# Kernel optimization log

Measured on AMD Instinct MI355X. Metric: run time of the kernel, lower is better.

The kernel has to match this reference:

```python
"""One chunk-causal hybrid residual layer of a streaming encoder trunk.

x: (BATCH, SEQ, D_MODEL) float32 residual stream; c: (BATCH, D_MODEL) float32 per-sequence
conditioning vector. Returns (BATCH, SEQ, D_MODEL).

Per layer:
  mod = Linear(SiLU(c)) -> shift/scale/gate for the mixer and FFN sub-layers (adaLN)
  h = RMSNorm(x) * (1 + scale_m) + shift_m
  one combined input projection of h, columns partitioned into
    [GLA q | GLA k | GLA v | GLA output gate | GLA low-rank decay | diff q | diff k | diff v | gate_gla | gate_diff]
  branch A: gated linear attention (GLA) with low-rank data-dependent decay, chunk-causal
  branch B: differential attention with QK-norm, NoPE, block-causal chunk mask
  each branch -> D_MODEL, merged by per-channel sigmoid gates, one output projection
  x += gate_m * out
  x += gate_f * SwiGLU(RMSNorm(x) * (1 + scale_f) + shift_f)
"""
import math
import jax
import jax.numpy as jnp
from jax import lax
import numpy as np

D_MODEL = 1024
BATCH = 16
SEQ = 4096
DEPTH = 1

CHUNK = 64
Q_BLOCK = 128
EPS = 1e-6
NEG_INF = -1e30

GLA_HEADS = 4
GLA_HEAD_K = 64
GLA_HEAD_V = 128
GLA_K = GLA_HEADS * GLA_HEAD_K
GLA_V = GLA_HEADS * GLA_HEAD_V
GLA_LOW_RANK = 16
GLA_TAU = 16.0

DIFF_HEADS = 4
DIFF_HEAD_QK = 64
DIFF_HEAD_V = 2 * DIFF_HEAD_QK
DIFF_QK = DIFF_HEADS * 2 * DIFF_HEAD_QK
DIFF_V = DIFF_HEADS * DIFF_HEAD_V

FFN_HIDDEN = ((-(-8 * D_MODEL // 3) + 255) // 256) * 256
N_MOD = 6

IN_SIZES = (GLA_K, GLA_K, GLA_V, GLA_V, GLA_LOW_RANK, DIFF_QK, DIFF_QK, DIFF_V, D_MODEL, D_MODEL)
IN_COLS = sum(IN_SIZES)


def _rmsnorm(x, g):
    xf = x.astype(jnp.float32)
    y = xf * lax.rsqrt(jnp.mean(xf * xf, axis=-1, keepdims=True) + EPS)
    return (y * g.astype(jnp.float32)).astype(x.dtype)


def _split_heads(t, n_heads):
    b, s, w = t.shape
    return t.reshape(b, s, n_heads, w // n_heads).transpose(0, 2, 1, 3)


def _merge_heads(t):
    b, h, s, d = t.shape
    return t.transpose(0, 2, 1, 3).reshape(b, s, h * d)


def _gla_chunked(q, k, v, log_alpha):
    """Chunk-causal gated linear attention.
    q, k, log_alpha: (B, H, S, Dk); v: (B, H, S, Dv) -> (B, H, S, Dv).
    Earlier chunks reach frame t through the recurrent state S_t = diag(alpha_t) S_{t-1} + k_t^T v_t.
    Inside a chunk every frame reads every frame, weighted by the product of the
    per-channel decays lying between the two positions (either direction).
    """
    b, h, s, dk = q.shape
    dv = v.shape[-1]
    n = s // CHUNK
    f32 = jnp.float32
    qf = q.astype(f32).reshape(b, h, n, CHUNK, dk)
    kf = k.astype(f32).reshape(b, h, n, CHUNK, dk)
    vf = v.astype(f32).reshape(b, h, n, CHUNK, dv)
    cum = jnp.cumsum(log_alpha.astype(f32).reshape(b, h, n, CHUNK, dk), axis=3)
    cum_last = cum[:, :, :, -1:, :]
    q_fwd = qf * jnp.exp(cum)
    k_fwd = kf * jnp.exp(-cum)
    q_bwd = qf * jnp.exp(-cum)
    k_bwd = kf * jnp.exp(cum)
    pos = jnp.arange(CHUNK)
    lower = pos[:, None] >= pos[None, :]
    a_intra = jnp.where(lower,
                        jnp.einsum('bhnld,bhnmd->bhnlm', q_fwd, k_fwd),
                        jnp.einsum('bhnld,bhnmd->bhnlm', q_bwd, k_bwd))
    o_intra = jnp.einsum('bhnlm,bhnmv->bhnlv', a_intra, vf)
    chunk_kv = jnp.einsum('bhnld,bhnlv->bhndv', kf * jnp.exp(cum_last - cum), vf)
    chunk_decay = jnp.exp(cum_last[:, :, :, 0, :])

    def step(state, inp):
        kv_c, dec_c = inp
        return dec_c[..., None] * state + kv_c, state

    _, states = lax.scan(step, jnp.zeros((b, h, dk, dv), f32),
                         (jnp.moveaxis(chunk_kv, 2, 0), jnp.moveaxis(chunk_decay, 2, 0)))
    states = jnp.moveaxis(states, 0, 2)
    o_inter = jnp.einsum('bhnld,bhndv->bhnlv', q_fwd, states)
    return (o_intra + o_inter).reshape(b, h, s, dv).astype(v.dtype)


def _diff_attention(q, k, v, lam):
    """Differential attention with block-causal chunk mask, swept over query blocks.
    q, k: (B, H, S, 2, Dh) (already QK-normed); v: (B, H, S, Dv) -> (B, H, S, Dv).
    """
    b, h, s, _, dh = q.shape
    n_blk = s // Q_BLOCK
    scale = dh ** -0.5
    key_chunk = jnp.arange(s) // CHUNK
    q_blocks = jnp.moveaxis(q.reshape(b, h, n_blk, Q_BLOCK, 2, dh), 2, 0)

    def one_block(args):
        q_blk, blk = args
        q_chunk = (blk * Q_BLOCK + jnp.arange(Q_BLOCK)) // CHUNK
        visible = key_chunk[None, :] <= q_chunk[:, None]
        scores = jnp.einsum('bhqmd,bhkmd->bhmqk', q_blk, k).astype(jnp.float32) * scale
        probs = jax.nn.softmax(jnp.where(visible, scores, NEG_INF), axis=-1)
        weights = probs[:, :, 0] - lam * probs[:, :, 1]
        return jnp.einsum('bhqk,bhkd->bhqd', weights.astype(v.dtype), v)

    out = lax.map(one_block, (q_blocks, jnp.arange(n_blk)))
    return jnp.moveaxis(out, 0, 2).reshape(b, h, s, v.shape[-1])


def setup_inputs(seed: int = 0) -> dict:
    key = jax.random.key(seed)
    ks = jax.random.split(key, 24)
    f32 = jnp.float32
    nrm = lambda k, shape, s: jax.random.normal(k, shape, f32) * s
    gain = lambda k, shape: 1.0 + 0.01 * jax.random.normal(k, shape, f32)
    return {
        "x": nrm(ks[0], (BATCH, SEQ, D_MODEL), 1.0),
        "c": nrm(ks[1], (BATCH, D_MODEL), 1.0),
        "w_ada": nrm(ks[2], (DEPTH, D_MODEL, N_MOD * D_MODEL), 0.5 * D_MODEL ** -0.5),
        "b_ada": nrm(ks[3], (DEPTH, N_MOD * D_MODEL), 0.01),
        "g_mix": gain(ks[4], (DEPTH, D_MODEL)),
        "w_in": nrm(ks[5], (DEPTH, D_MODEL, IN_COLS), D_MODEL ** -0.5),
        "w_alpha_up": nrm(ks[6], (DEPTH, GLA_LOW_RANK, GLA_K), GLA_LOW_RANK ** -0.5),
        "b_alpha": nrm(ks[7], (DEPTH, GLA_K), 0.1),
        "g_gla_out": gain(ks[8], (DEPTH, GLA_HEAD_V)),
        "g_diff_q": gain(ks[9], (DEPTH, DIFF_HEAD_QK)),
        "g_diff_k": gain(ks[10], (DEPTH, DIFF_HEAD_QK)),
        "lambda_q1": nrm(ks[11], (DEPTH, DIFF_HEAD_QK), 0.1),
        "lambda_k1": nrm(ks[12], (DEPTH, DIFF_HEAD_QK), 0.1),
        "lambda_q2": nrm(ks[13], (DEPTH, DIFF_HEAD_QK), 0.1),
        "lambda_k2": nrm(ks[14], (DEPTH, DIFF_HEAD_QK), 0.1),
        "g_diff_out": gain(ks[15], (DEPTH, DIFF_HEAD_V)),
        "w_br_gla": nrm(ks[16], (DEPTH, GLA_V, D_MODEL), GLA_V ** -0.5),
        "w_br_diff": nrm(ks[17], (DEPTH, DIFF_V, D_MODEL), DIFF_V ** -0.5),
        "w_out": nrm(ks[18], (DEPTH, D_MODEL, D_MODEL), D_MODEL ** -0.5),
        "g_ffn": gain(ks[19], (DEPTH, D_MODEL)),
        "w_ffn_in": nrm(ks[20], (DEPTH, D_MODEL, 2 * FFN_HIDDEN), D_MODEL ** -0.5),
        "w_ffn_out": nrm(ks[21], (DEPTH, FFN_HIDDEN, D_MODEL), FFN_HIDDEN ** -0.5),
    }


def reference(x, c, w_ada, b_ada, g_mix, w_in, w_alpha_up, b_alpha, g_gla_out,
              g_diff_q, g_diff_k, lambda_q1, lambda_k1, lambda_q2, lambda_k2, g_diff_out,
              w_br_gla, w_br_diff, w_out, g_ffn, w_ffn_in, w_ffn_out):
    b, s, _ = x.shape
    offsets = np.cumsum(IN_SIZES)[:-1].tolist()
    c_act = jax.nn.silu(c)
    for l in range(DEPTH):
        lambda_init = 0.8 - 0.6 * math.exp(-0.3 * l)
        mod = c_act @ w_ada[l] + b_ada[l]
        sh_m, sc_m, gt_m, sh_f, sc_f, gt_f = [m[:, None, :] for m in jnp.split(mod, N_MOD, axis=-1)]

        h = _rmsnorm(x, g_mix[l]) * (1.0 + sc_m) + sh_m
        proj = h @ w_in[l]
        gq, gk, gv, gr, ga, dq, dk, dv, pre_g_gla, pre_g_diff = jnp.split(proj, offsets, axis=-1)

        log_alpha = jax.nn.log_sigmoid((ga @ w_alpha_up[l] + b_alpha[l]).astype(jnp.float32)) / GLA_TAU
        o_gla = _gla_chunked(_split_heads(gq, GLA_HEADS) * (GLA_HEAD_K ** -0.5),
                             _split_heads(gk, GLA_HEADS),
                             _split_heads(gv, GLA_HEADS),
                             _split_heads(log_alpha, GLA_HEADS))
        o_gla = _merge_heads(_rmsnorm(o_gla, g_gla_out[l])) * jax.nn.silu(gr)
        y_gla = o_gla @ w_br_gla[l]

        q = _rmsnorm(dq.reshape(b, s, DIFF_HEADS, 2, DIFF_HEAD_QK), g_diff_q[l]).transpose(0, 2, 1, 3, 4)
        k = _rmsnorm(dk.reshape(b, s, DIFF_HEADS, 2, DIFF_HEAD_QK), g_diff_k[l]).transpose(0, 2, 1, 3, 4)
        v = _split_heads(dv, DIFF_HEADS)
        lam = (jnp.exp(jnp.sum(lambda_q1[l].astype(jnp.float32) * lambda_k1[l].astype(jnp.float32)))
               - jnp.exp(jnp.sum(lambda_q2[l].astype(jnp.float32) * lambda_k2[l].astype(jnp.float32)))
               + lambda_init)
        o_diff = _diff_attention(q, k, v, lam)
        o_diff = _merge_heads(_rmsnorm(o_diff, g_diff_out[l]) * (1.0 - lambda_init))
        y_diff = o_diff @ w_br_diff[l]

        mixed = jax.nn.sigmoid(pre_g_gla) * y_gla + jax.nn.sigmoid(pre_g_diff) * y_diff
        x = x + gt_m * (mixed @ w_out[l])

        h2 = _rmsnorm(x, g_ffn[l]) * (1.0 + sc_f) + sh_f
        gate, up = jnp.split(h2 @ w_ffn_in[l], 2, axis=-1)
        x = x + gt_f * ((jax.nn.silu(gate) * up) @ w_ffn_out[l])
    return x
```

## Files before the change

### kernel.hip

```cpp
#include <hip/hip_runtime.h>
#include <hip/hip_cooperative_groups.h>
#include <cstdio>
#include <cstdint>
namespace cg = cooperative_groups;

#define LAS __attribute__((address_space(3)))
typedef unsigned short bf16_t;
typedef short bf16x8 __attribute__((ext_vector_type(8)));
typedef float f32x4 __attribute__((ext_vector_type(4)));
typedef float f32x16 __attribute__((ext_vector_type(16)));
typedef float f32x2 __attribute__((ext_vector_type(2)));
typedef unsigned u32x4 __attribute__((ext_vector_type(4)));
typedef unsigned u32x2 __attribute__((ext_vector_type(2)));
typedef __bf16 bf16x2_t __attribute__((ext_vector_type(2)));

__device__ __forceinline__ unsigned pk2(float lo, float hi) { f32x2 v = {lo, hi}; bf16x2_t b = __builtin_convertvector(v, bf16x2_t); return __builtin_bit_cast(unsigned, b); }
__device__ __forceinline__ float bf_lo(unsigned u) { return __uint_as_float(u << 16); }
__device__ __forceinline__ float bf_hi(unsigned u) { return __uint_as_float(u & 0xffff0000u); }
__device__ __forceinline__ float bf1(bf16_t u) { return __uint_as_float(((unsigned)u) << 16); }
__device__ __forceinline__ float sigmoidf_(float x) { return __builtin_amdgcn_rcpf(1.0f + __builtin_amdgcn_exp2f(x * -1.4426950408889634f)); }
__device__ __forceinline__ float siluf_(float x) { return x * __builtin_amdgcn_rcpf(1.0f + __builtin_amdgcn_exp2f(x * -1.4426950408889634f)); }
__device__ __forceinline__ int tid_fresh() { int t = threadIdx.x; asm volatile("" : "+v"(t)); return t; }
__device__ __forceinline__ int crow(int r, int hi) { return (r & 3) + 8 * (r >> 2) + 4 * hi; }
__device__ __forceinline__ float wave_sum(float v) {
// ... 83 lines not shown
#define PG8_SA(b, h) (((b) * 2 + (h)) * HTB)
#define PG8_SB(b, h) ((4 + (b) * 2 + (h)) * HTB)
#define PG8_STAGE(bufoff, gbase, voff) do { _Pragma("unroll") for (int _i = 0; _i < 2; ++_i) \
        __builtin_amdgcn_global_load_lds((const unsigned*)((const char*)(gbase) + (voff)[_i]), (LAS unsigned*)(lds + (bufoff) + ldsw + _i * 8192), 16, 0, 0); } while (0)
#define PG8_LDA(dst, b, h) do { _Pragma("unroll") for (int m = 0; m < 4; ++m) _Pragma("unroll") for (int k = 0; k < 2; ++k) dst[m][k] = *(const LAS bf16x8*)(lds + PG8_SA(b, h) + aoff + m * 2048 + k * 1024); } while (0)
#define PG8_LDB(dst, b, h) do { _Pragma("unroll") for (int n = 0; n < 2; ++n) _Pragma("unroll") for (int k = 0; k < 2; ++k) dst[n][k] = *(const LAS bf16x8*)(lds + PG8_SB(b, h) + boff + n * 2048 + k * 1024); } while (0)
#define PG8_MMA(ai, bj, At, Bt) do { __builtin_amdgcn_s_setprio(1); _Pragma("unroll") for (int m = 0; m < 4; ++m) _Pragma("unroll") for (int n = 0; n < 2; ++n) _Pragma("unroll") for (int k = 0; k < 2; ++k) \
        acc[ai][bj][m][n] = __builtin_amdgcn_mfma_f32_16x16x32_bf16(Bt[n][k], At[m][k], acc[ai][bj][m][n], 0, 0, 0); __builtin_amdgcn_s_setprio(0); } while (0)
#define PG8_WAIT_V(n) asm volatile("s_waitcnt vmcnt(" #n ")" ::: "memory")
#define PG8_WAIT_L(n) asm volatile("s_waitcnt lgkmcnt(" #n ")" ::: "memory")
#define PG8_BAR __builtin_amdgcn_s_barrier()
#define PG8_SCHED __builtin_amdgcn_sched_barrier(0)
    Unit cur, nxt; int ui = 0;
    if (!S.next(0, cur)) return;
    f32x4 acc[2][2][4][2];
#pragma unroll
    for (int a = 0; a < 2; ++a)
#pragma unroll
        for (int b = 0; b < 2; ++b)
#pragma unroll
            for (int m = 0; m < 4; ++m)
#pragma unroll
                for (int n = 0; n < 2; ++n) acc[a][b][m][n] = (f32x4){0.f, 0.f, 0.f, 0.f};
    bf16x8 At[4][2], B0[2][2], B1[2][2];
    const char* cA = (const char*)(cur.seg ? g.A1 : g.A0) + (size_t)cur.pm * tstep; const char* cB = (const char*)(cur.seg ? g.B1 : g.B0) + (size_t)cur.pn * tstep;
    if constexpr (SP2) {
        PG8_STAGE(PG8_SB(0, 0), cB, voffB); PG8_STAGE(PG8_SB(0, 1), cB + hstep, voffB); PG8_STAGE(PG8_SA(0, 0), cA, voffA); PG8_STAGE(PG8_SA(0, 1), cA + hstep, voffA);
        if (wr == 1) PG8_BAR;
        PG8_WAIT_V(2); PG8_BAR;
        PG8_STAGE(PG8_SB(1, 0), cB + kstep, voffB); PG8_STAGE(PG8_SA(1, 0), cA + kstep, voffA); PG8_STAGE(PG8_SB(1, 1), cB + hstep + kstep, voffB);
        PG8_WAIT_V(6); PG8_BAR;
    } else {
        PG8_STAGE(PG8_SB(0, 0), cB, voffB); PG8_STAGE(PG8_SA(0, 0), cA, voffA); PG8_STAGE(PG8_SB(0, 1), cB + hstep, voffB); PG8_STAGE(PG8_SA(0, 1), cA + hstep, voffA);
        if (wr == 1) PG8_BAR;
        PG8_WAIT_V(4); PG8_BAR;
        PG8_STAGE(PG8_SB(1, 0), cB + kstep, voffB); PG8_STAGE(PG8_SA(1, 0), cA + kstep, voffA); PG8_STAGE(PG8_SB(1, 1), cB + hstep + kstep, voffB);
        PG8_WAIT_V(6); PG8_BAR;
    }
    for (;;) {
        const bool has_next = S.next(ui + 1, nxt);
        const char* nA = has_next ? (const char*)(nxt.seg ? g.A1 : g.A0) + (size_t)nxt.pm * tstep : cA; const char* nB = has_next ? (const char*)(nxt.seg ? g.B1 : g.B0) + (size_t)nxt.pn * tstep : cB;
        for (int t = 0; t < nt; t += 2) {
            const bool last = (t == nt - 2);
            const char* a1 = cA + (size_t)(t + 1) * kstep;
            const char* a2 = last ? nA : cA + (size_t)(t + 2) * kstep; const char* b2 = last ? nB : cB + (size_t)(t + 2) * kstep;
            const char* a3 = a2 + kstep; const char* b3 = b2 + kstep;
            if constexpr (SP2) {
            PG8_LDB(B0, 0, 0); PG8_LDB(B1, 0, 1); PG8_SCHED; PG8_LDA(At, 0, 0); PG8_STAGE(PG8_SA(1, 1), a1 + hstep, voffA);
            PG8_WAIT_V(8); PG8_WAIT_L(0); PG8_BAR; PG8_MMA(0, 0, At, B0); PG8_MMA(0, 1, At, B1); PG8_BAR; PG8_SCHED;
            PG8_LDA(At, 0, 1); PG8_STAGE(PG8_SB(0, 0), b2, voffB); PG8_STAGE(PG8_SB(0, 1), b2 + hstep, voffB); PG8_STAGE(PG8_SA(0, 0), a2, voffA);
            PG8_WAIT_V(8); PG8_WAIT_L(0); PG8_BAR; PG8_MMA(1, 0, At, B0); PG8_MMA(1, 1, At, B1); PG8_BAR; PG8_SCHED;
            PG8_LDB(B0, 1, 0); PG8_LDB(B1, 1, 1); PG8_SCHED; PG8_LDA(At, 1, 0); PG8_STAGE(PG8_SA(0, 1), a2 + hstep, voffA);
            PG8_WAIT_V(8); PG8_WAIT_L(0); PG8_BAR; PG8_MMA(0, 0, At, B0); PG8_MMA(0, 1, At, B1); PG8_BAR; PG8_SCHED;
            PG8_LDA(At, 1, 1); PG8_STAGE(PG8_SB(1, 0), b3, voffB); PG8_STAGE(PG8_SB(1, 1), b3 + hstep, voffB); PG8_STAGE(PG8_SA(1, 0), a3, voffA);
            PG8_WAIT_V(8); PG8_WAIT_L(0); PG8_BAR; PG8_MMA(1, 0, At, B0); PG8_MMA(1, 1, At, B1); PG8_BAR; PG8_SCHED;
            } else {
            PG8_LDB(B0, 0, 0); PG8_SCHED; PG8_LDA(At, 0, 0); PG8_STAGE(PG8_SA(1, 1), a1 + hstep, voffA);
            PG8_WAIT_L(8); PG8_BAR; PG8_WAIT_L(0); PG8_MMA(0, 0, At, B0); PG8_BAR; PG8_SCHED;
            PG8_LDB(B1, 0, 1); PG8_STAGE(PG8_SB(0, 0), b2, voffB);
            PG8_BAR; PG8_WAIT_L(0); PG8_MMA(0, 1, At, B1); PG8_BAR;
            PG8_LDA(At, 0, 1); PG8_STAGE(PG8_SA(0, 0), a2, voffA);
            PG8_BAR; PG8_WAIT_L(0); PG8_MMA(1, 0, At, B0); PG8_BAR; PG8_SCHED;
            PG8_STAGE(PG8_SB(0, 1), b2 + hstep, voffB);
            PG8_WAIT_V(6); PG8_BAR; PG8_MMA(1, 1, At, B1); PG8_BAR;
            PG8_LDB(B0, 1, 0); PG8_SCHED; PG8_LDA(At, 1, 0); PG8_STAGE(PG8_SA(0, 1), a2 + hstep, voffA);
            PG8_WAIT_L(8); PG8_BAR; PG8_WAIT_L(0); PG8_MMA(0, 0, At, B0); PG8_BAR; PG8_SCHED;
            PG8_LDB(B1, 1, 1); PG8_STAGE(PG8_SB(1, 0), b3, voffB);
            PG8_BAR; PG8_WAIT_L(0); PG8_MMA(0, 1, At, B1); PG8_BAR;
            PG8_LDA(At, 1, 1); PG8_STAGE(PG8_SA(1, 0), a3, voffA);
            PG8_BAR; PG8_WAIT_L(0); PG8_MMA(1, 0, At, B0); PG8_BAR; PG8_SCHED;
            PG8_STAGE(PG8_SB(1, 1), b3 + hstep, voffB);
            PG8_WAIT_V(6); PG8_BAR; PG8_MMA(1, 1, At, B1); PG8_BAR;
            }
        }
        if constexpr (ALIGN_EPI) { if (wr == 0) PG8_BAR; }
        bool keep = false;
        if constexpr (Epi::DUAL) { if (cur.seg == 0) { E.mid(acc, cur, wr, wc, fr, fq); keep = true; } }
        if (!keep) E(acc, cur, wr, wc, fr, fq);
        if (!has_next) break;
        if (!keep) {
#pragma unroll
        for (int a = 0; a < 2; ++a)
#pragma unroll
            for (int b = 0; b < 2; ++b)
#pragma unroll
                for (int m = 0; m < 4; ++m)
#pragma unroll
                    for (int n = 0; n < 2; ++n) acc[a][b][m][n] = (f32x4){0.f, 0.f, 0.f, 0.f};
        }
        cur = nxt; cA = nA; cB = nB; ++ui;
        if constexpr (ALIGN_EPI) { if (wr == 1) PG8_BAR; }
    }
    PG8_WAIT_V(0);
    if constexpr (!ALIGN_EPI) { if (wr == 0) PG8_BAR; }
    PG8_BAR;
#undef PG8_SA
#undef PG8_SB
#undef PG8_STAGE
#undef PG8_LDA
#undef PG8_LDB
#undef PG8_MMA
#undef PG8_WAIT_V
#undef PG8_WAIT_L
#undef PG8_BAR
#undef PG8_SCHED
}

typedef f32x4 AccT[2][2][4][2];

struct EpiInA {
    static constexpr int PERM = 1; static constexpr bool DUAL = false;
    bf16_t *GQ, *GK, *GR, *DQ, *DK, *G1, *G2; float* LA; const float *b_alpha, *gain_q, *gain_k;
    __device__ __forceinline__ void operator()(const AccT& acc, const Unit& u, int wr, int wc, int fr, int fq) const {
        const int pn = u.pn; const int row0 = u.pm * BM + wr * 64 + fr;
        if (pn == 2) {
#pragma unroll
            for (int bj = 0; bj < 2; ++bj) { const int c = bj * HALF + wc * 32 + 8 * fq;
                const f32x4 b0 = *(const f32x4*)(b_alpha + c), b1 = *(const f32x4*)(b_alpha + c + 4);
#pragma unroll
                for (int ai = 0; ai < 2; ++ai)
#pragma unroll
                    for (int m = 0; m < 4; ++m) { float* p = LA + (size_t)(row0 + ai * HALF + m * 16) * 256 + c;
                        f32x4 v0 = acc[ai][bj][m][0] + b0, v1 = acc[ai][bj][m][1] + b1, o0, o1;
#pragma unroll
                        for (int j = 0; j < 4; ++j) { o0[j] = (fminf(v0[j], 0.f) - __logf(1.f + __expf(-fabsf(v0[j])))) * 0.0625f; o1[j] = (fminf(v1[j], 0.f) - __logf(1.f + __expf(-fabsf(v1[j])))) * 0.0625f; }
                        *(f32x4*)p = o0; *(f32x4*)(p + 4) = o1; } }
            return;
        }
        if (pn >= 5 && pn < 9) {
            const bool isq = pn < 7; bf16_t* dst = isq ? DQ : DK; const float* gain = isq ? gain_q : gain_k; const int cb = (isq ? pn - 5 : pn - 7) * 256 + 64 * wc;
            const float osc = isq ? 0.125f * LOG2E : 1.0f;
            f32x4 gv[2][2];
#pragma unroll
            for (int bj = 0; bj < 2; ++bj)
#pragma unroll
                for (int n = 0; n < 2; ++n) gv[bj][n] = *(const f32x4*)(gain + 32 * bj + 8 * fq + 4 * n);
#pragma unroll
            for (int ai = 0; ai < 2; ++ai)
#pragma unroll
                for (int m = 0; m < 4; ++m) { float ss = 0.f;
#pragma unroll
                    for (int bj = 0; bj < 2; ++bj)
#pragma unroll
                        for (int n = 0; n < 2; ++n) { const f32x4 x = acc[ai][bj][m][n]; ss += (x[0] * x[0] + x[1] * x[1]) + (x[2] * x[2] + x[3] * x[3]); }
                    ss += __shfl_xor(ss, 16); ss += __shfl_xor(ss, 32);
                    const float rn = __builtin_amdgcn_rsqf(ss * (1.0f / 64.0f) + EPS) * osc;
                    bf16_t* p = dst + (size_t)(row0 + ai * HALF + m * 16) * 512 + cb + 8 * fq;
#pragma unroll
                    for (int bj = 0; bj < 2; ++bj) { const f32x4 v0 = acc[ai][bj][m][0] * rn * gv[bj][0], v1 = acc[ai][bj][m][1] * rn * gv[bj][1];
                        u32x4 w; w.x = pk2(v0[0], v0[1]); w.y = pk2(v0[2], v0[3]); w.z = pk2(v1[0], v1[1]); w.w = pk2(v1[2], v1[3]);
                        *(u32x4*)(p + 32 * bj) = w; } }
            return;
        }
        int mode, ldc, cb; bf16_t* dst;
        float sc = 1.f;
        if (pn == 0) { mode = 0; dst = GQ; ldc = 256; cb = 0; sc = 0.125f; }
        else if (pn == 1) { mode = 0; dst = GK; ldc = 256; cb = 0; }
        else if (pn < 5) { mode = 1; dst = GR; ldc = 512; cb = (pn - 3) * 256; }
        else if (pn < 13) { mode = 2; dst = G1; ldc = 1024; cb = (pn - 9) * 256; }
        else { mode = 2; dst = G2; ldc = 1024; cb = (pn - 13) * 256; }
#pragma unroll
        for (int ai = 0; ai < 2; ++ai)
#pragma unroll
            for (int m = 0; m < 4; ++m) { bf16_t* p = dst + (size_t)(row0 + ai * HALF + m * 16) * ldc + cb + wc * 32 + 8 * fq;
#pragma unroll
                for (int bj = 0; bj < 2; ++bj) { f32x4 v0 = acc[ai][bj][m][0], v1 = acc[ai][bj][m][1];
                    if (mode == 0) { v0 = v0 * sc; v1 = v1 * sc; }
                    else if (mode == 1) {
#pragma unroll
                        for (int j = 0; j < 4; ++j) { v0[j] = siluf_(v0[j]); v1[j] = siluf_(v1[j]); } }
                    else {
#pragma unroll
                        for (int j = 0; j < 4; ++j) { v0[j] = sigmoidf_(v0[j]); v1[j] = sigmoidf_(v1[j]); } }
                    u32x4 w; w.x = pk2(v0[0], v0[1]); w.y = pk2(v0[2], v0[3]); w.z = pk2(v1[0], v1[1]); w.w = pk2(v1[2], v1[3]);
                    if (mode == 2) __builtin_nontemporal_store(w, (u32x4*)(p + bj * HALF));
                    else *(u32x4*)(p + bj * HALF) = w; } }
    }
};

struct EpiInV {
    static constexpr int PERM = 2; static constexpr bool DUAL = false;
    bf16_t* VT;
    __device__ __forceinline__ void operator()(const AccT& acc, const Unit& u, int wr, int wc, int fr, int fq) const {
        const int ch0 = u.pm * BM + wr * 64 + fr; const int tok0 = u.pn * BM + wc * 32 + 8 * fq; const int b = tok0 >> 12, s0 = tok0 & 4095;
#pragma unroll
        for (int ai = 0; ai < 2; ++ai)
#pragma unroll
            for (int m = 0; m < 4; ++m) { bf16_t* p = VT + ((size_t)b * 1024 + ch0 + ai * HALF + m * 16) * SEQ + s0;
#pragma unroll
                for (int bj = 0; bj < 2; ++bj) { const f32x4 v0 = acc[ai][bj][m][0], v1 = acc[ai][bj][m][1];
                    u32x4 w; w.x = pk2(v0[0], v0[1]); w.y = pk2(v0[2], v0[3]); w.z = pk2(v1[0], v1[1]); w.w = pk2(v1[2], v1[3]);
                    *(u32x4*)(p + bj * HALF) = w; } }
    }
};

struct EpiMerge {
    static constexpr int PERM = 1; static constexpr bool DUAL = true;
    const bf16_t *G1, *G2; bf16_t* MIX;
    __device__ __forceinline__ void mid(AccT& acc, const Unit& u, int wr, int wc, int fr, int fq) const {
        const size_t off0 = (size_t)(u.pm * BM + wr * 64 + fr) * 1024 + u.pn * BM + wc * 32 + 8 * fq;
#pragma unroll
        for (int ai = 0; ai < 2; ++ai)
#pragma unroll
            for (int m = 0; m < 4; ++m)
#pragma unroll
                for (int bj = 0; bj < 2; ++bj) { const size_t off = off0 + (size_t)(ai * HALF + m * 16) * 1024 + bj * HALF;
                    const u32x4 a = __builtin_nontemporal_load((const u32x4*)(G1 + off)), b = *(const u32x4*)(G2 + off);
                    f32x4 r0, r1;
                    r0[0] = bf_lo(a.x) * __builtin_amdgcn_rcpf(bf_lo(b.x)); r0[1] = bf_hi(a.x) * __builtin_amdgcn_rcpf(bf_hi(b.x));
                    r0[2] = bf_lo(a.y) * __builtin_amdgcn_rcpf(bf_lo(b.y)); r0[3] = bf_hi(a.y) * __builtin_amdgcn_rcpf(bf_hi(b.y));
                    r1[0] = bf_lo(a.z) * __builtin_amdgcn_rcpf(bf_lo(b.z)); r1[1] = bf_hi(a.z) * __builtin_amdgcn_rcpf(bf_hi(b.z));
                    r1[2] = bf_lo(a.w) * __builtin_amdgcn_rcpf(bf_lo(b.w)); r1[3] = bf_hi(a.w) * __builtin_amdgcn_rcpf(bf_hi(b.w));
                    acc[ai][bj][m][0] = acc[ai][bj][m][0] * r0; acc[ai][bj][m][1] = acc[ai][bj][m][1] * r1; }
    }
    __device__ __forceinline__ void operator()(const AccT& acc, const Unit& u, int wr, int wc, int fr, int fq) const {
        const size_t off0 = (size_t)(u.pm * BM + wr * 64 + fr) * 1024 + u.pn * BM + wc * 32 + 8 * fq;
#pragma unroll
        for (int ai = 0; ai < 2; ++ai)
#pragma unroll
            for (int m = 0; m < 4; ++m)
#pragma unroll
                for (int bj = 0; bj < 2; ++bj) { const size_t off = off0 + (size_t)(ai * HALF + m * 16) * 1024 + bj * HALF;
                    const u32x4 b = __builtin_nontemporal_load((const u32x4*)(G2 + off));
                    const f32x4 v0 = acc[ai][bj][m][0], v1 = acc[ai][bj][m][1];
                    u32x4 w; w.x = pk2(v0[0] * bf_lo(b.x), v0[1] * bf_hi(b.x)); w.y = pk2(v0[2] * bf_lo(b.y), v0[3] * bf_hi(b.y));
                    w.z = pk2(v1[0] * bf_lo(b.z), v1[1] * bf_hi(b.z)); w.w = pk2(v1[2] * bf_lo(b.w), v1[3] * bf_hi(b.w));
                    *(u32x4*)(MIX + off) = w; }
    }
};

template <bool BB, bool OB>
struct EpiResid {
    static constexpr int PERM = 1; static constexpr bool DUAL = false;
    const void* base; void* out; const float* gate;
    __device__ __forceinline__ void operator()(const AccT& acc, const Unit& u, int wr, int wc, int fr, int fq) const {
        const int row0 = u.pm * BM + wr * 64 + fr; const int col0 = u.pn * BM + wc * 32 + 8 * fq; const int b = row0 >> 12;
        f32x4 gt[2][2];
#pragma unroll
        for (int bj = 0; bj < 2; ++bj)
#pragma unroll
            for (int n = 0; n < 2; ++n) gt[bj][n] = *(const f32x4*)(gate + (size_t)b * NMOD + col0 + bj * HALF + n * 4);
#pragma unroll
        for (int ai = 0; ai < 2; ++ai)
#pragma unroll
            for (int m = 0; m < 4; ++m) { const size_t off = (size_t)(row0 + ai * HALF + m * 16) * DM + col0;
#pragma unroll
                for (int bj = 0; bj < 2; ++bj) { f32x4 b0, b1;
                    if constexpr (BB) { const u32x4 w = *(const u32x4*)((const bf16_t*)base + off + bj * HALF);
                        b0 = (f32x4){bf_lo(w.x), bf_hi(w.x), bf_lo(w.y), bf_hi(w.y)}; b1 = (f32x4){bf_lo(w.z), bf_hi(w.z), bf_lo(w.w), bf_hi(w.w)}; }
                    else { b0 = __builtin_nontemporal_load((const f32x4*)((const float*)base + off + bj * HALF)); b1 = __builtin_nontemporal_load((const f32x4*)((const float*)base + off + bj * HALF + 4)); }
                    const f32x4 o0 = b0 + gt[bj][0] * acc[ai][bj][m][0], o1 = b1 + gt[bj][1] * acc[ai][bj][m][1];
                    if constexpr (OB) { u32x4 w; w.x = pk2(o0[0], o0[1]); w.y = pk2(o0[2], o0[3]); w.z = pk2(o1[0], o1[1]); w.w = pk2(o1[2], o1[3]);
                        *(u32x4*)((bf16_t*)out + off + bj * HALF) = w; }
                    else { __builtin_nontemporal_store(o0, (f32x4*)((float*)out + off + bj * HALF)); __builtin_nontemporal_store(o1, (f32x4*)((float*)out + off + bj * HALF + 4)); } } }
    }
};

struct EpiSwiglu {
    static constexpr int PERM = 1; static constexpr bool DUAL = false;
    bf16_t* ACT;
    __device__ __forceinline__ void operator()(const AccT& acc, const Unit& u, int wr, int wc, int fr, int fq) const {
        const int row0 = u.pm * BM + wr * 64 + fr; const int col0 = u.pn * HALF + wc * 32 + 8 * fq;
#pragma unroll
        for (int ai = 0; ai < 2; ++ai)
#pragma unroll
            for (int m = 0; m < 4; ++m) { const f32x4 g0 = acc[ai][0][m][0], g1 = acc[ai][0][m][1], u0 = acc[ai][1][m][0], u1 = acc[ai][1][m][1];
                f32x4 o0, o1;
#pragma unroll
                for (int j = 0; j < 4; ++j) { o0[j] = siluf_(g0[j]) * u0[j]; o1[j] = siluf_(g1[j]) * u1[j]; }
                u32x4 w; w.x = pk2(o0[0], o0[1]); w.y = pk2(o0[2], o0[3]); w.z = pk2(o1[0], o1[1]); w.w = pk2(o1[2], o1[3]);
                *(u32x4*)(ACT + (size_t)(row0 + ai * HALF + m * 16) * FFH + col0) = w; }
    }
};
}

__device__ __forceinline__ void tr_item(const float* __restrict__ W, int ldw, int c0, int k0, bf16_t* __restrict__ WT, int K, int dst0, LAS float* scr, int lane) {
#pragma unroll
    for (int i = 0; i < 32; ++i) { const int kk = 2 * i + (lane >> 5); scr[kk * 33 + (lane & 31)] = __builtin_nontemporal_load(W + (size_t)(k0 + kk) * ldw + c0 + (lane & 31)); }
    asm volatile("s_waitcnt lgkmcnt(0)" ::: "memory");
    const int c = lane & 7;
#pragma unroll
    for (int j = 0; j < 4; ++j) { const int n = (lane >> 3) + 8 * j; const LAS float* s = scr + (8 * c) * 33 + n;
        u32x4 o; o.x = pk2(s[0 * 33], s[1 * 33]); o.y = pk2(s[2 * 33], s[3 * 33]); o.z = pk2(s[4 * 33], s[5 * 33]); o.w = pk2(s[6 * 33], s[7 * 33]);
        *(u32x4*)(WT + (size_t)(dst0 + n) * K + k0 + 8 * c) = o; }
    asm volatile("s_waitcnt lgkmcnt(0)" ::: "memory");
}

struct Args {
    const float* in[22]; float* out; unsigned char* ws; int ph_lo, ph_hi;
};

__device__ __forceinline__ int wa_src(int nb) {
    const int t = nb >> 3, q = nb & 7;
    if (t == 0) return C_GQ + 32 * q;
    if (t == 1) return C_GK + 32 * q;
    if (t == 2) return -1;
    if (t < 5) return C_GR + (t - 3) * 256 + 32 * q;
    if (t < 9) { const int base = (t < 7) ? C_DQ + (t - 5) * 256 : C_DK + (t - 7) * 256; const int bj = q >> 2, wc = q & 3; return base + 64 * wc + 32 * bj; }
    if (t < 13) return C_G1 + (t - 9) * 256 + 32 * q;
    return C_G2 + (t - 13) * 256 + 32 * q;
}

__device__ __forceinline__ void phase0(const Args& a, LAS unsigned char* lds, int G) {
    const int tid = tid_fresh(), lane = tid & 63, wid = __builtin_amdgcn_readfirstlane(tid >> 6);
    unsigned char* ws = a.ws;
    const float* c_in = a.in[1]; const float* w_ada = a.in[2]; const float* b_ada = a.in[3];
    const float* w_in = a.in[5]; const float* w_up = a.in[6];
    float* mod = (float*)(ws + WS_MOD);
    if (blockIdx.x == 0 && tid < 64) {
        const float* lq1 = a.in[11]; const float* lk1 = a.in[12]; const float* lq2 = a.in[13]; const float* lk2 = a.in[14];
        const float s1 = wave_sum(lq1[lane] * lk1[lane]), s2 = wave_sum(lq2[lane] * lk2[lane]);
        if (lane < 16) ((unsigned*)(ws + WS_MISC))[8 + lane] = 0u;
        if (lane == 0) { ((unsigned*)(ws + WS_MISC))[0] = 0u; ((unsigned*)(ws + WS_MISC))[2] = 0u; ((float*)(ws + WS_MISC))[1] = __expf(s1) - __expf(s2) + 0.2f; }
    }
    if ((int)blockIdx.x < NMOD / 64) {
        LAS float* scT = (LAS float*)lds;
        LAS float* red = (LAS float*)(lds + 65536);
        for (int idx = tid; idx < 16 * 1024; idx += 512) { const int b = idx >> 10, k = idx & 1023; scT[k * 16 + b] = siluf_(c_in[idx]); }
        __syncthreads();
        const int n0 = blockIdx.x * 64;
        float acc[16];
#pragma unroll
        for (int b = 0; b < 16; ++b) acc[b] = 0.f;
        const float* wp = w_ada + (size_t)(wid * 128) * NMOD + n0 + lane;
#pragma unroll 8
        for (int k = 0; k < 128; ++k) { const float wv = wp[(size_t)k * NMOD]; const LAS f32x4* s4 = (const LAS f32x4*)(scT + (wid * 128 + k) * 16);
#pragma unroll
            for (int q = 0; q < 4; ++q) { const f32x4 s = s4[q]; acc[4 * q] += s[0] * wv; acc[4 * q + 1] += s[1] * wv; acc[4 * q + 2] += s[2] * wv; acc[4 * q + 3] += s[3] * wv; } }
#pragma unroll
        for (int b = 0; b < 16; ++b) red[(wid * 16 + b) * 64 + lane] = acc[b];
        __syncthreads();
        for (int o = tid; o < 1024; o += 512) { const int b = o >> 6, l = o & 63; float s = b_ada[n0 + l];
#pragma unroll
            for (int w = 0; w < 8; ++w) s += red[(w * 16 + b) * 64 + l];
            mod[(size_t)b * NMOD + n0 + l] = s; }
        __syncthreads();
    }
    LAS float* scr = (LAS float*)(lds + wid * 16384);
    const int NADA = (G > NMOD / 64) ? NMOD / 64 : G;
    const bool isada = (int)blockIdx.x < NADA;
    const int nslot = isada ? 1 : 2;
    const int slot0 = isada ? 2 * (G - NADA) * 8 + (int)blockIdx.x * 8 + wid : 2 * (((int)blockIdx.x - NADA) * 8 + wid);
    const int NSLOT = 2 * (G - NADA) * 8 + NADA * 8;
    bf16_t* WA = (bf16_t*)(ws + WS_WA); bf16_t* WV = (bf16_t*)(ws + WS_WV); bf16_t* WBG = (bf16_t*)(ws + WS_WBG); bf16_t* WBD = (bf16_t*)(ws + WS_WBD);
    bf16_t* WO = (bf16_t*)(ws + WS_WO); bf16_t* WF1 = (bf16_t*)(ws + WS_WF1); bf16_t* WF2 = (bf16_t*)(ws + WS_WF2);
    constexpr int I_A = 136 * 16, I_V = 32 * 16, I_BG = 32 * 8, I_BD = 32 * 8, I_O = 32 * 16, I_F1 = 176 * 16, I_F2 = 32 * 44;
    constexpr int NITEMS = I_A + I_V + I_BG + I_BD + I_O + I_F1 + I_F2;
    for (int itb = 0; itb < NITEMS; itb += NSLOT) for (int sl = 0; sl < nslot; ++sl) {
        const int it = itb + slot0 + sl; if (it >= NITEMS) continue;
        int r = it;
        if (r < I_A) { const int nb = r >> 4, kb = r & 15; const int src = wa_src(nb); if (src >= 0) tr_item(w_in, INCOLS, src, 64 * kb, WA, 1024, 32 * nb, scr, lane); continue; } r -= I_A;
        if (r < I_V) { const int nb = r >> 4, kb = r & 15; const int src = (nb < 16) ? C_GV + 32 * nb : C_DV + 32 * (nb - 16); tr_item(w_in, INCOLS, src, 64 * kb, WV, 1024, 32 * nb, scr, lane); continue; } r -= I_V;
        if (r < I_BG) { const int nb = r >> 3, kb = r & 7; tr_item(a.in[16], 1024, 32 * nb, 64 * kb, WBG, 512, 32 * nb, scr, lane); continue; } r -= I_BG;
        if (r < I_BD) { const int nb = r >> 3, kb = r & 7; tr_item(a.in[17], 1024, 32 * nb, 64 * kb, WBD, 512, 32 * nb, scr, lane); continue; } r -= I_BD;
        if (r < I_O) { const int nb = r >> 4, kb = r & 15; tr_item(a.in[18], 1024, 32 * nb, 64 * kb, WO, 1024, 32 * nb, scr, lane); continue; } r -= I_O;
        if (r < I_F1) { const int nb = r >> 4, kb = r & 15; const int t = nb >> 3, q = nb & 7; const int src = (q >> 2) * FFH + 128 * t + 32 * (q & 3);
            tr_item(a.in[20], 2 * FFH, src, 64 * kb, WF1, 1024, 32 * nb, scr, lane); continue; } r -= I_F1;
        { const int nb = r / 44, kb = r % 44; tr_item(a.in[21], 1024, 32 * nb, 64 * kb, WF2, FFH, 32 * nb, scr, lane); }
    }
    for (int i = blockIdx.x * 512 + tid; i < 256 * 128; i += G * 512) {
        const int j = i & 255, k0 = (i >> 8) * 8;
        float up[16];
#pragma unroll
        for (int r = 0; r < 16; ++r) up[r] = w_up[r * 256 + j];
        float o[8];
#pragma unroll
        for (int e = 0; e < 8; ++e) { const float* wr_ = w_in + (size_t)(k0 + e) * INCOLS + C_GA; float s = 0.f;
#pragma unroll
            for (int r = 0; r < 16; ++r) s += wr_[r] * up[r];
            o[e] = s; }
        u32x4 w; w.x = pk2(o[0], o[1]); w.y = pk2(o[2], o[3]); w.z = pk2(o[4], o[5]); w.w = pk2(o[6], o[7]);
        *(u32x4*)(WA + (size_t)(512 + j) * 1024 + k0) = w;
    }
}

__device__ __forceinline__ void norm_rows(const float* __restrict__ X, const float* __restrict__ g, const float* __restrict__ mod, int sh_off, int sc_off, bf16_t* __restrict__ H, int G) {
    const int tid = tid_fresh(), lane = tid & 63, wid = tid >> 6;
    const int gw = blockIdx.x * 8 + wid, NGW = G * 8;
    for (int row0 = gw; row0 < MTOK; row0 += 2 * NGW) {
        f32x4 v[2][4]; float ss[2] = {0.f, 0.f};
#pragma unroll
        for (int q = 0; q < 2; ++q) { const int rq = (row0 + q * NGW < MTOK) ? row0 + q * NGW : row0; const f32x4* xr = (const f32x4*)(X + (size_t)rq * DM) + lane;
#pragma unroll
            for (int j = 0; j < 4; ++j) v[q][j] = __builtin_nontemporal_load(xr + 64 * j); }
#pragma unroll
        for (int q = 0; q < 2; ++q)
#pragma unroll
            for (int j = 0; j < 4; ++j) ss[q] += (v[q][j][0] * v[q][j][0] + v[q][j][1] * v[q][j][1]) + (v[q][j][2] * v[q][j][2] + v[q][j][3] * v[q][j][3]);
#pragma unroll
        for (int q = 0; q < 2; ++q) { const int row = (row0 + q * NGW < MTOK) ? row0 + q * NGW : row0; const int b = row >> 12;
            const float rn = __builtin_amdgcn_rsqf(wave_sum(ss[q]) * (1.0f / DM) + EPS);
            const float* mb = mod + (size_t)b * NMOD;
            u32x2* o8 = (u32x2*)(H + (size_t)row * DM) + lane;
#pragma unroll
            for (int j = 0; j < 4; ++j) { const int c = 4 * (lane + 64 * j);
                const f32x4 gv = *(const f32x4*)(g + c), sc = *(const f32x4*)(mb + sc_off + c), sh = *(const f32x4*)(mb + sh_off + c);
                const f32x4 y = v[q][j] * rn * gv * (sc + 1.0f) + sh;
                u32x2 w; w.x = pk2(y[0], y[1]); w.y = pk2(y[2], y[3]); o8[64 * j] = w; } }
    }
}

__device__ __forceinline__ void norm_rows_bf(const bf16_t* __restrict__ X, const float* __restrict__ g, const float* __restrict__ mod, int sh_off, int sc_off, bf16_t* __restrict__ H, int G) {
    const int tid = tid_fresh(), lane = tid & 63, wid = tid >> 6;
    const int gw = blockIdx.x * 8 + wid, NGW = G * 8;
    for (int row0 = gw; row0 < MTOK; row0 += 2 * NGW) {
        u32x4 w[2][2]; float ss[2] = {0.f, 0.f};
#pragma unroll
        for (int q = 0; q < 2; ++q) { const int rq = (row0 + q * NGW < MTOK) ? row0 + q * NGW : row0; const u32x4* xr = (const u32x4*)(X + (size_t)rq * DM + 16 * lane);
            w[q][0] = xr[0]; w[q][1] = xr[1]; }
#pragma unroll
        for (int q = 0; q < 2; ++q) { const int row = (row0 + q * NGW < MTOK) ? row0 + q * NGW : row0; const int b = row >> 12;
            float v[16];
#pragma unroll
            for (int e = 0; e < 2; ++e) { v[8 * e] = bf_lo(w[q][e].x); v[8 * e + 1] = bf_hi(w[q][e].x); v[8 * e + 2] = bf_lo(w[q][e].y); v[8 * e + 3] = bf_hi(w[q][e].y);
                v[8 * e + 4] = bf_lo(w[q][e].z); v[8 * e + 5] = bf_hi(w[q][e].z); v[8 * e + 6] = bf_lo(w[q][e].w); v[8 * e + 7] = bf_hi(w[q][e].w); }
#pragma unroll
            for (int i = 0; i < 16; ++i) ss[q] += v[i] * v[i];
            const float rn = __builtin_amdgcn_rsqf(wave_sum(ss[q]) * (1.0f / DM) + EPS);
            const float* mb = mod + (size_t)b * NMOD; const int c = 16 * lane;
            unsigned o[8];
#pragma unroll
            for (int j = 0; j < 4; ++j) { const f32x4 gv = *(const f32x4*)(g + c + 4 * j), sc = *(const f32x4*)(mb + sc_off + c + 4 * j), sh = *(const f32x4*)(mb + sh_off + c + 4 * j);
                const f32x4 x = (f32x4){v[4 * j], v[4 * j + 1], v[4 * j + 2], v[4 * j + 3]};
                const f32x4 y = x * rn * gv * (sc + 1.0f) + sh; o[2 * j] = pk2(y[0], y[1]); o[2 * j + 1] = pk2(y[2], y[3]); }
            u32x4* op = (u32x4*)(H + (size_t)row * DM + c);
            op[0] = (u32x4){o[0], o[1], o[2], o[3]}; op[1] = (u32x4){o[4], o[5], o[6], o[7]}; }
    }
}

__device__ __forceinline__ void attn_unit(LAS unsigned char* lds, const bf16_t* __restrict__ DQ, const bf16_t* __restrict__ DK, const bf16_t* __restrict__ VT,
                                          bf16_t* __restrict__ OD, const float* __restrict__ g_out, float lam, int b, int h, int qb) {
    const int tid = tid_fresh(), lane = tid & 63, r = lane & 31, hh = lane >> 5;
    const int wid = __builtin_amdgcn_readfirstlane(tid >> 6), sub = wid & 3, map = wid >> 2;
    constexpr int STB = 32768, ST_V = 16384;
    const size_t tok0 = (size_t)b * SEQ;
    bf16x8 qf[4];
    { const bf16_t* qp = DQ + (tok0 + qb * 128 + sub * 32 + r) * 512 + h * 128 + map * 64 + hh * 8;
#pragma unroll
      for (int s = 0; s < 4; ++s) qf[s] = *(const bf16x8*)(qp + 16 * s); }
    asm volatile("" : "+v"(qf[0]), "+v"(qf[1]), "+v"(qf[2]), "+v"(qf[3]));
    const char* ksrc[2]; const char* vsrc[2];
#pragma unroll
    for (int i = 0; i < 2; ++i) { const int key = (4 * i + (lane >> 4)) & 7, c = (lane & 7) ^ key;
        const int krow = ((wid & 3) * 2 + i) * 8 + (lane >> 3), vrow = (wid * 2 + i) * 8 + (lane >> 3);
        ksrc[i] = (const char*)(DK + (tok0 + krow) * 512 + h * 128 + map * 64 + c * 8);
        vsrc[i] = (const char*)(VT + ((size_t)b * 1024 + 512 + h * 128 + vrow) * SEQ + c * 8); }
    const unsigned dbase = (unsigned)wid * 2048u;
#define AT_DMA(t, st) do { _Pragma("unroll") for (int i_ = 0; i_ < 2; ++i_) { \
        __builtin_amdgcn_global_load_lds((const unsigned*)(ksrc[i_] + (size_t)(t) * 65536), (LAS unsigned*)(lds + (st) * STB + dbase + i_ * 1024), 16, 0, 0); \
        __builtin_amdgcn_global_load_lds((const unsigned*)(vsrc[i_] + (size_t)(t) * 128), (LAS unsigned*)(lds + (st) * STB + ST_V + dbase + i_ * 1024), 16, 0, 0); } } while (0)
    const int NT = 2 * qb + 2, my_nt = (sub < 2) ? NT - 1 : NT;
    f32x16 o[4];
#pragma unroll
// ... 461 lines not shown
```

Baseline: 2.660 ms.

## Pair gate weight columns so one tile computes both sigmoid gates and their ratio

The weight column permutation is changed so that each output tile in the input-projection GEMM holds matching gate_gla and gate_diff columns side by side. The epilogue then computes sig(g1)/sig(g2) and sig(g2) together and stores both, so the merge epilogue reads one value instead of two and drops its per-element reciprocals. Nontemporal load and store hints on these gate buffers are removed. The cost is extra exp and rcp work in the projection epilogue, plus the risk of getting the column remapping wrong.

```diff
diff --git a/kernel.hip b/kernel.hip
--- a/kernel.hip
+++ b/kernel.hip
@@ -259,13 +259,30 @@
                         *(u32x4*)(p + 32 * bj) = w; } }
             return;
         }
+        if (pn >= 9) {
+            const int cb = (pn - 9) * HALF + wc * 32 + 8 * fq;
+#pragma unroll
+            for (int ai = 0; ai < 2; ++ai)
+#pragma unroll
+                for (int m = 0; m < 4; ++m) { const size_t off = (size_t)(row0 + ai * HALF + m * 16) * 1024 + cb;
+                    float rr[8], s2[8];
+#pragma unroll
+                    for (int n = 0; n < 2; ++n)
+#pragma unroll
+                        for (int j = 0; j < 4; ++j) { const float e1 = __builtin_amdgcn_exp2f(acc[ai][0][m][n][j] * -LOG2E), e2 = __builtin_amdgcn_exp2f(acc[ai][1][m][n][j] * -LOG2E);
+                            const float q2 = __builtin_amdgcn_rcpf(1.0f + e2); s2[4 * n + j] = q2; rr[4 * n + j] = (1.0f + e2) * __builtin_amdgcn_rcpf(1.0f + e1); }
+                    u32x4 w; w.x = pk2(rr[0], rr[1]); w.y = pk2(rr[2], rr[3]); w.z = pk2(rr[4], rr[5]); w.w = pk2(rr[6], rr[7]);
+                    *(u32x4*)(G1 + off) = w;
+                    w.x = pk2(s2[0], s2[1]); w.y = pk2(s2[2], s2[3]); w.z = pk2(s2[4], s2[5]); w.w = pk2(s2[6], s2[7]);
+                    *(u32x4*)(G2 + off) = w; }
+            return;
+        }
         int mode, ldc, cb; bf16_t* dst;
         float sc = 1.f;
         if (pn == 0) { mode = 0; dst = GQ; ldc = 256; cb = 0; sc = 0.125f; }
         else if (pn == 1) { mode = 0; dst = GK; ldc = 256; cb = 0; }
         else if (pn < 5) { mode = 1; dst = GR; ldc = 512; cb = (pn - 3) * 256; }
-        else if (pn < 13) { mode = 2; dst = G1; ldc = 1024; cb = (pn - 9) * 256; }
-        else { mode = 2; dst = G2; ldc = 1024; cb = (pn - 13) * 256; }
+        else { mode = 1; dst = GR; ldc = 512; cb = 0; }
 #pragma unroll
         for (int ai = 0; ai < 2; ++ai)
 #pragma unroll
@@ -280,8 +297,7 @@
 #pragma unroll
                         for (int j = 0; j < 4; ++j) { v0[j] = sigmoidf_(v0[j]); v1[j] = sigmoidf_(v1[j]); } }
                     u32x4 w; w.x = pk2(v0[0], v0[1]); w.y = pk2(v0[2], v0[3]); w.z = pk2(v1[0], v1[1]); w.w = pk2(v1[2], v1[3]);
-                    if (mode == 2) __builtin_nontemporal_store(w, (u32x4*)(p + bj * HALF));
-                    else *(u32x4*)(p + bj * HALF) = w; } }
+                    *(u32x4*)(p + bj * HALF) = w; } }
     }
 };
 
@@ -312,12 +328,8 @@
             for (int m = 0; m < 4; ++m)
 #pragma unroll
                 for (int bj = 0; bj < 2; ++bj) { const size_t off = off0 + (size_t)(ai * HALF + m * 16) * 1024 + bj * HALF;
-                    const u32x4 a = __builtin_nontemporal_load((const u32x4*)(G1 + off)), b = *(const u32x4*)(G2 + off);
-                    f32x4 r0, r1;
-                    r0[0] = bf_lo(a.x) * __builtin_amdgcn_rcpf(bf_lo(b.x)); r0[1] = bf_hi(a.x) * __builtin_amdgcn_rcpf(bf_hi(b.x));
-                    r0[2] = bf_lo(a.y) * __builtin_amdgcn_rcpf(bf_lo(b.y)); r0[3] = bf_hi(a.y) * __builtin_amdgcn_rcpf(bf_hi(b.y));
-                    r1[0] = bf_lo(a.z) * __builtin_amdgcn_rcpf(bf_lo(b.z)); r1[1] = bf_hi(a.z) * __builtin_amdgcn_rcpf(bf_hi(b.z));
-                    r1[2] = bf_lo(a.w) * __builtin_amdgcn_rcpf(bf_lo(b.w)); r1[3] = bf_hi(a.w) * __builtin_amdgcn_rcpf(bf_hi(b.w));
+                    const u32x4 a = *(const u32x4*)(G1 + off);
+                    const f32x4 r0 = (f32x4){bf_lo(a.x), bf_hi(a.x), bf_lo(a.y), bf_hi(a.y)}, r1 = (f32x4){bf_lo(a.z), bf_hi(a.z), bf_lo(a.w), bf_hi(a.w)};
                     acc[ai][bj][m][0] = acc[ai][bj][m][0] * r0; acc[ai][bj][m][1] = acc[ai][bj][m][1] * r1; }
     }
     __device__ __forceinline__ void operator()(const AccT& acc, const Unit& u, int wr, int wc, int fr, int fq) const {
@@ -328,7 +340,7 @@
             for (int m = 0; m < 4; ++m)
 #pragma unroll
                 for (int bj = 0; bj < 2; ++bj) { const size_t off = off0 + (size_t)(ai * HALF + m * 16) * 1024 + bj * HALF;
-                    const u32x4 b = __builtin_nontemporal_load((const u32x4*)(G2 + off));
+                    const u32x4 b = *(const u32x4*)(G2 + off);
                     const f32x4 v0 = acc[ai][bj][m][0], v1 = acc[ai][bj][m][1];
                     u32x4 w; w.x = pk2(v0[0] * bf_lo(b.x), v0[1] * bf_hi(b.x)); w.y = pk2(v0[2] * bf_lo(b.y), v0[3] * bf_hi(b.y));
                     w.z = pk2(v1[0] * bf_lo(b.z), v1[1] * bf_hi(b.z)); w.w = pk2(v1[2] * bf_lo(b.w), v1[3] * bf_hi(b.w));
@@ -404,8 +416,7 @@
     if (t == 2) return -1;
     if (t < 5) return C_GR + (t - 3) * 256 + 32 * q;
     if (t < 9) { const int base = (t < 7) ? C_DQ + (t - 5) * 256 : C_DK + (t - 7) * 256; const int bj = q >> 2, wc = q & 3; return base + 64 * wc + 32 * bj; }
-    if (t < 13) return C_G1 + (t - 9) * 256 + 32 * q;
-    return C_G2 + (t - 13) * 256 + 32 * q;
+    { const int u = t - 9; return ((q >> 2) ? C_G2 : C_G1) + 128 * u + 32 * (q & 3); }
 }
 
 __device__ __forceinline__ void phase0(const Args& a, LAS unsigned char* lds, int G) {
```

Result: no change. 2.651 ms, median of 2 (-0.3%).
